# Performance work log

Hardware: AMD Instinct MI355X
Metric: run time of the kernel (lower is better)

The kernel has to match this reference:

```python
"""One inference step (DEPTH layers) of a hybrid chunk-causal streaming encoder.

Per layer: h = RMSNorm(x); ONE combined input projection h @ w_in whose columns are split among
  * head group A (Conformer convolution module, 512 channels): GLU -> causal depthwise conv (width 31)
    -> LayerNorm over channels -> swish
  * head group B (differential attention, 4 heads, q/k head dim 64 per map, value dim 128):
    softmax(q1 k1^T + bias) - lambda * softmax(q2 k2^T + bias) over the block-causal chunk mask,
    T5 relative-position bias (32 buckets, table shared by all layers), per-head RMSNorm * (1 - lambda_init)
  outputs concatenated over groups -> ONE output projection -> residual add;
then h2 = RMSNorm(x); PEER product-key single-neuron expert retrieval (16384 experts, 8 heads, top-16)
-> residual add. A final RMSNorm closes the trunk.

Inputs:
  x_prompt   (BATCH, SEQ, D_MODEL)            first SEQ frames of BATCH new streams (positions 0..SEQ-1)
  x_sample   (DEC_BATCH, DEC_SEQ, D_MODEL)    next frames of DEC_BATCH running streams (positions PAST_LEN..)
  cache_k    (DEPTH, DEC_BATCH, PAST_LEN, N_HEADS, 2, HEAD_DIM)  cached k1/k2 rows
  cache_v    (DEPTH, DEC_BATCH, PAST_LEN, N_HEADS, V_DIM)        cached value rows
  state_conv (DEPTH, DEC_BATCH, CONV_WIDTH-1, C_CONV)            last GLU outputs feeding the depthwise conv
  + weights.
Returns the tuple
  (y_prompt  (BATCH, SEQ, D_MODEL),
   y_sample  (DEC_BATCH, DEC_SEQ, D_MODEL),
   k_prompt  (DEPTH, BATCH, SEQ, N_HEADS, 2, HEAD_DIM),
   v_prompt  (DEPTH, BATCH, SEQ, N_HEADS, V_DIM),
   conv_prompt (DEPTH, BATCH, CONV_WIDTH-1, C_CONV),
   k_sample  (DEPTH, DEC_BATCH, DEC_SEQ, N_HEADS, 2, HEAD_DIM),
   v_sample  (DEPTH, DEC_BATCH, DEC_SEQ, N_HEADS, V_DIM),
   conv_sample (DEPTH, DEC_BATCH, CONV_WIDTH-1, C_CONV)).
"""
import math
import jax, jax.numpy as jnp
from jax import lax

D_MODEL = 1024
BATCH = 16
SEQ = 2048
DEPTH = 1
DEC_BATCH = 8
DEC_SEQ = 64
PAST_LEN = 2048

CHUNK = 64
D_MIX = D_MODEL
C_CONV = D_MIX // 2
CONV_WIDTH = 31
N_HEADS = 4
HEAD_DIM = (D_MIX - C_CONV) // (2 * N_HEADS)
V_DIM = 2 * HEAD_DIM
QK_WIDTH = N_HEADS * 2 * HEAD_DIM
ATTN_WIDTH = N_HEADS * V_DIM
D_IN = 2 * C_CONV + 2 * QK_WIDTH + ATTN_WIDTH
N_BUCKETS = 32
MAX_DISTANCE = 128
Q_BLOCK = 128
N_KEYS = 128
N_EXPERTS = N_KEYS * N_KEYS
R_HEADS = 8
TOPK = 16
D_QUERY = 256
D_HALF = D_QUERY // 2
PEER_BLOCK = 128
EPS = 1e-6
NEG = -1e30


def _lambda_init(layer):
    return 0.8 - 0.6 * math.exp(-0.3 * layer)


def _rmsnorm(x, g):
    xf = x.astype(jnp.float32)
    y = xf * lax.rsqrt(jnp.mean(xf * xf, axis=-1, keepdims=True) + EPS)
    return (y * g.astype(jnp.float32)).astype(x.dtype)


def _rel_bucket(rel):
    nb = N_BUCKETS // 2
    max_exact = nb // 2
    ret = jnp.where(rel > 0, nb, 0)
    n = jnp.abs(rel)
    nf = jnp.maximum(n, 1).astype(jnp.float32)
    large = max_exact + (jnp.log(nf / max_exact) / math.log(MAX_DISTANCE / max_exact)
                         * (nb - max_exact)).astype(jnp.int32)
    large = jnp.minimum(large, nb - 1)
    return ret + jnp.where(n < max_exact, n, large)


def _project(x, g_mix, w_in):
    B, S, _ = x.shape
    z = _rmsnorm(x, g_mix) @ w_in
    glu_in, q, k, v = jnp.split(z, [2 * C_CONV, 2 * C_CONV + QK_WIDTH, 2 * C_CONV + 2 * QK_WIDTH], axis=-1)
    a = glu_in[..., :C_CONV] * jax.nn.sigmoid(glu_in[..., C_CONV:])
    q = q.reshape(B, S, N_HEADS, 2, HEAD_DIM)
    k = k.reshape(B, S, N_HEADS, 2, HEAD_DIM)
    v = v.reshape(B, S, N_HEADS, V_DIM)
    return a, q, k, v


def _conv_branch(a, left, conv_w, conv_b, ln_g, ln_b):
    padded = jnp.concatenate([left, a], axis=1)
    y = lax.conv_general_dilated(padded, conv_w[:, None, :], window_strides=(1,), padding='VALID',
                                 dimension_numbers=('NWC', 'WIO', 'NWC'), feature_group_count=C_CONV)
    yf = (y + conv_b).astype(jnp.float32)
    mu = jnp.mean(yf, axis=-1, keepdims=True)
    var = jnp.mean((yf - mu) ** 2, axis=-1, keepdims=True)
    yn = (yf - mu) * lax.rsqrt(var + EPS) * ln_g.astype(jnp.float32) + ln_b.astype(jnp.float32)
    return jax.nn.silu(yn).astype(a.dtype), padded[:, -(CONV_WIDTH - 1):]


def _diff_attn(q, k, v, q_pos, k_pos, rel_bias, lam):
    logits = jnp.einsum('bqhmd,bkhmd->bhmqk', q, k).astype(jnp.float32) * (HEAD_DIM ** -0.5)
    bias = jnp.moveaxis(rel_bias[_rel_bucket(k_pos[None, :] - q_pos[:, None])].astype(jnp.float32), -1, 0)
    logits = logits + bias[None, :, None]
    mask = (k_pos[None, :] // CHUNK) <= (q_pos[:, None] // CHUNK)
    p = jax.nn.softmax(jnp.where(mask, logits, NEG), axis=-1)
    attn = p[:, :, 0] - lam * p[:, :, 1]
    return jnp.einsum('bhqk,bkhe->bqhe', attn.astype(v.dtype), v)


def _subln(o, g, lambda_init):
    of = o.astype(jnp.float32)
    y = of * lax.rsqrt(jnp.mean(of * of, axis=-1, keepdims=True) + EPS) * g.astype(jnp.float32)
    y = y * (1.0 - lambda_init)
    B, S = o.shape[:2]
    return y.reshape(B, S, ATTN_WIDTH).astype(o.dtype)


def _peer(h, w_query, sub_keys, peer_u, peer_v):
    B, S, D = h.shape
    T = B * S
    n_blk = -(-T // PEER_BLOCK)
    flat = jnp.pad(h.reshape(T, D), ((0, n_blk * PEER_BLOCK - T), (0, 0))).reshape(n_blk, PEER_BLOCK, D)

    def one_block(xb):
        q = (xb @ w_query).reshape(PEER_BLOCK, R_HEADS, 2, D_HALF)
        s = jnp.einsum('trpd,rpnd->trpn', q, sub_keys).astype(jnp.float32)
        s_top, i_top = lax.top_k(s, TOPK)
        cand = s_top[:, :, 0, :, None] + s_top[:, :, 1, None, :]
        cand_idx = i_top[:, :, 0, :, None] * N_KEYS + i_top[:, :, 1, None, :]
        best, pos = lax.top_k(cand.reshape(PEER_BLOCK, R_HEADS, TOPK * TOPK), TOPK)
        idx = jnp.take_along_axis(cand_idx.reshape(PEER_BLOCK, R_HEADS, TOPK * TOPK), pos, axis=-1)
        gate = jax.nn.softmax(best, axis=-1)
        act = jax.nn.gelu(jnp.einsum('trkd,td->trk', peer_u[idx], xb).astype(jnp.float32), approximate=False)
        coef = (gate * act).astype(xb.dtype)
        return jnp.einsum('trk,trkd->td', coef, peer_v[idx])

    out = lax.map(one_block, flat)
    return out.reshape(n_blk * PEER_BLOCK, D)[:T].reshape(B, S, D)


def setup_inputs(seed: int = 0) -> dict:
    key = jax.random.key(seed)
    ks = jax.random.split(key, 24)
    nrm = lambda k, shape, s: jax.random.normal(k, shape, jnp.float32) * s
    return {
        "x_prompt": nrm(ks[0], (BATCH, SEQ, D_MODEL), 1.0),
        "x_sample": nrm(ks[1], (DEC_BATCH, DEC_SEQ, D_MODEL), 1.0),
        "cache_k": nrm(ks[2], (DEPTH, DEC_BATCH, PAST_LEN, N_HEADS, 2, HEAD_DIM), 1.0),
        "cache_v": nrm(ks[3], (DEPTH, DEC_BATCH, PAST_LEN, N_HEADS, V_DIM), 1.0),
        "state_conv": nrm(ks[4], (DEPTH, DEC_BATCH, CONV_WIDTH - 1, C_CONV), 0.5),
        "g_mix": 1.0 + nrm(ks[5], (DEPTH, D_MODEL), 0.02),
        "w_in": nrm(ks[6], (DEPTH, D_MODEL, D_IN), D_MODEL ** -0.5),
        "conv_w": nrm(ks[7], (DEPTH, CONV_WIDTH, C_CONV), CONV_WIDTH ** -0.5),
        "conv_b": nrm(ks[8], (DEPTH, C_CONV), 0.02),
        "conv_ln_g": 1.0 + nrm(ks[9], (DEPTH, C_CONV), 0.02),
        "conv_ln_b": nrm(ks[10], (DEPTH, C_CONV), 0.02),
        "lambda_q1": nrm(ks[11], (DEPTH, HEAD_DIM), 0.1),
        "lambda_k1": nrm(ks[12], (DEPTH, HEAD_DIM), 0.1),
        "lambda_q2": nrm(ks[13], (DEPTH, HEAD_DIM), 0.1),
        "lambda_k2": nrm(ks[14], (DEPTH, HEAD_DIM), 0.1),
        "subln_g": 1.0 + nrm(ks[15], (DEPTH, V_DIM), 0.02),
        "rel_bias": nrm(ks[16], (N_BUCKETS, N_HEADS), 0.5),
        "w_out": nrm(ks[17], (DEPTH, D_MIX, D_MODEL), D_MIX ** -0.5),
        "g_ffn": 1.0 + nrm(ks[18], (DEPTH, D_MODEL), 0.02),
        "w_query": nrm(ks[19], (DEPTH, D_MODEL, R_HEADS * D_QUERY), D_MODEL ** -0.5),
        "sub_keys": nrm(ks[20], (DEPTH, R_HEADS, 2, N_KEYS, D_HALF), D_HALF ** -0.5),
        "peer_u": nrm(ks[21], (DEPTH, N_EXPERTS, D_MODEL), D_MODEL ** -0.5),
        "peer_v": nrm(ks[22], (DEPTH, N_EXPERTS, D_MODEL), 0.25),
        "g_final": 1.0 + nrm(ks[23], (D_MODEL,), 0.02),
    }


def reference(x_prompt, x_sample, cache_k, cache_v, state_conv, g_mix, w_in, conv_w, conv_b,
              conv_ln_g, conv_ln_b, lambda_q1, lambda_k1, lambda_q2, lambda_k2, subln_g, rel_bias,
              w_out, g_ffn, w_query, sub_keys, peer_u, peer_v, g_final):
    B, S, _ = x_prompt.shape
    Bd, Sd, _ = x_sample.shape
    past = cache_k.shape[2]
    pos_p = jnp.arange(S, dtype=jnp.int32)
    pos_s = past + jnp.arange(Sd, dtype=jnp.int32)
    pos_all = jnp.arange(past + Sd, dtype=jnp.int32)

    xp, xs = x_prompt, x_sample
    kp_l, vp_l, cp_l, ks_l, vs_l, cs_l = [], [], [], [], [], []
    for l in range(DEPTH):
        lam_init = _lambda_init(l)
        lam = (jnp.exp(jnp.sum(lambda_q1[l].astype(jnp.float32) * lambda_k1[l].astype(jnp.float32)))
               - jnp.exp(jnp.sum(lambda_q2[l].astype(jnp.float32) * lambda_k2[l].astype(jnp.float32)))
               + lam_init)

        a_p, q_p, k_p, v_p = _project(xp, g_mix[l], w_in[l])
        zero_left = jnp.zeros((B, CONV_WIDTH - 1, C_CONV), a_p.dtype)
        conv_p, tail_p = _conv_branch(a_p, zero_left, conv_w[l], conv_b[l], conv_ln_g[l], conv_ln_b[l])
        outs = []
        for start in range(0, S, Q_BLOCK):
            stop = start + Q_BLOCK
            outs.append(_diff_attn(q_p[:, start:stop], k_p[:, :stop], v_p[:, :stop],
                                   pos_p[start:stop], pos_p[:stop], rel_bias, lam))
        att_p = _subln(jnp.concatenate(outs, axis=1), subln_g[l], lam_init)
        xp = xp + jnp.concatenate([conv_p, att_p], axis=-1) @ w_out[l]
        xp = xp + _peer(_rmsnorm(xp, g_ffn[l]), w_query[l], sub_keys[l], peer_u[l], peer_v[l])

        a_s, q_s, k_s, v_s = _project(xs, g_mix[l], w_in[l])
        conv_s, tail_s = _conv_branch(a_s, state_conv[l], conv_w[l], conv_b[l], conv_ln_g[l], conv_ln_b[l])
        keys = jnp.concatenate([cache_k[l], k_s], axis=1)
        vals = jnp.concatenate([cache_v[l], v_s], axis=1)
        att_s = _subln(_diff_attn(q_s, keys, vals, pos_s, pos_all, rel_bias, lam), subln_g[l], lam_init)
        xs = xs + jnp.concatenate([conv_s, att_s], axis=-1) @ w_out[l]
        xs = xs + _peer(_rmsnorm(xs, g_ffn[l]), w_query[l], sub_keys[l], peer_u[l], peer_v[l])

        kp_l.append(k_p); vp_l.append(v_p); cp_l.append(tail_p)
        ks_l.append(k_s); vs_l.append(v_s); cs_l.append(tail_s)

    y_prompt = _rmsnorm(xp, g_final)
    y_sample = _rmsnorm(xs, g_final)
    return (y_prompt, y_sample, jnp.stack(kp_l), jnp.stack(vp_l), jnp.stack(cp_l),
            jnp.stack(ks_l), jnp.stack(vs_l), jnp.stack(cs_l))
```

## Files before the change

### kernel.hip

```cpp
#include <hip/hip_runtime.h>
#include <hip/hip_cooperative_groups.h>
#include <cstdio>
#include <cstdint>
#include <cmath>
namespace cg = cooperative_groups;
#define CE_(a, b) do { const float t_ = fmaxf(a, b); b = fminf(a, b); a = t_; } while (0)
#define SORT16_DESC(V, O) do { CE_(V[(O)+0], V[(O)+1]); CE_(V[(O)+2], V[(O)+3]); CE_(V[(O)+0], V[(O)+2]); CE_(V[(O)+1], V[(O)+3]); CE_(V[(O)+1], V[(O)+2]); CE_(V[(O)+4], V[(O)+5]); CE_(V[(O)+6], V[(O)+7]); CE_(V[(O)+4], V[(O)+6]); CE_(V[(O)+5], V[(O)+7]); CE_(V[(O)+5], V[(O)+6]); CE_(V[(O)+0], V[(O)+4]); CE_(V[(O)+2], V[(O)+6]); CE_(V[(O)+2], V[(O)+4]); CE_(V[(O)+1], V[(O)+5]); CE_(V[(O)+3], V[(O)+7]); CE_(V[(O)+3], V[(O)+5]); CE_(V[(O)+1], V[(O)+2]); CE_(V[(O)+3], V[(O)+4]); CE_(V[(O)+5], V[(O)+6]); CE_(V[(O)+8], V[(O)+9]); CE_(V[(O)+10], V[(O)+11]); CE_(V[(O)+8], V[(O)+10]); CE_(V[(O)+9], V[(O)+11]); CE_(V[(O)+9], V[(O)+10]); CE_(V[(O)+12], V[(O)+13]); CE_(V[(O)+14], V[(O)+15]); CE_(V[(O)+12], V[(O)+14]); CE_(V[(O)+13], V[(O)+15]); CE_(V[(O)+13], V[(O)+14]); CE_(V[(O)+8], V[(O)+12]); CE_(V[(O)+10], V[(O)+14]); CE_(V[(O)+10], V[(O)+12]); CE_(V[(O)+9], V[(O)+13]); CE_(V[(O)+11], V[(O)+15]); CE_(V[(O)+11], V[(O)+13]); CE_(V[(O)+9], V[(O)+10]); CE_(V[(O)+11], V[(O)+12]); CE_(V[(O)+13], V[(O)+14]); CE_(V[(O)+0], V[(O)+8]); CE_(V[(O)+4], V[(O)+12]); CE_(V[(O)+4], V[(O)+8]); CE_(V[(O)+2], V[(O)+10]); CE_(V[(O)+6], V[(O)+14]); CE_(V[(O)+6], V[(O)+10]); CE_(V[(O)+2], V[(O)+4]); CE_(V[(O)+6], V[(O)+8]); CE_(V[(O)+10], V[(O)+12]); CE_(V[(O)+1], V[(O)+9]); CE_(V[(O)+5], V[(O)+13]); CE_(V[(O)+5], V[(O)+9]); CE_(V[(O)+3], V[(O)+11]); CE_(V[(O)+7], V[(O)+15]); CE_(V[(O)+7], V[(O)+11]); CE_(V[(O)+3], V[(O)+5]); CE_(V[(O)+7], V[(O)+9]); CE_(V[(O)+11], V[(O)+13]); CE_(V[(O)+1], V[(O)+2]); CE_(V[(O)+3], V[(O)+4]); CE_(V[(O)+5], V[(O)+6]); CE_(V[(O)+7], V[(O)+8]); CE_(V[(O)+9], V[(O)+10]); CE_(V[(O)+11], V[(O)+12]); CE_(V[(O)+13], V[(O)+14]); } while (0)
#define BITONIC16_DESC(V, O) do { CE_(V[(O)+0], V[(O)+8]); CE_(V[(O)+1], V[(O)+9]); CE_(V[(O)+2], V[(O)+10]); CE_(V[(O)+3], V[(O)+11]); CE_(V[(O)+4], V[(O)+12]); CE_(V[(O)+5], V[(O)+13]); CE_(V[(O)+6], V[(O)+14]); CE_(V[(O)+7], V[(O)+15]); CE_(V[(O)+0], V[(O)+4]); CE_(V[(O)+1], V[(O)+5]); CE_(V[(O)+2], V[(O)+6]); CE_(V[(O)+3], V[(O)+7]); CE_(V[(O)+8], V[(O)+12]); CE_(V[(O)+9], V[(O)+13]); CE_(V[(O)+10], V[(O)+14]); CE_(V[(O)+11], V[(O)+15]); CE_(V[(O)+0], V[(O)+2]); CE_(V[(O)+1], V[(O)+3]); CE_(V[(O)+4], V[(O)+6]); CE_(V[(O)+5], V[(O)+7]); CE_(V[(O)+8], V[(O)+10]); CE_(V[(O)+9], V[(O)+11]); CE_(V[(O)+12], V[(O)+14]); CE_(V[(O)+13], V[(O)+15]); CE_(V[(O)+0], V[(O)+1]); CE_(V[(O)+2], V[(O)+3]); CE_(V[(O)+4], V[(O)+5]); CE_(V[(O)+6], V[(O)+7]); CE_(V[(O)+8], V[(O)+9]); CE_(V[(O)+10], V[(O)+11]); CE_(V[(O)+12], V[(O)+13]); CE_(V[(O)+14], V[(O)+15]); } while (0)
namespace pg8 {
#define PG8_LAS __attribute__((address_space(3)))
typedef unsigned short bf16_t;
typedef short bf16x8 __attribute__((ext_vector_type(8)));
typedef float f32x4 __attribute__((ext_vector_type(4)));
typedef unsigned u32x4 __attribute__((ext_vector_type(4)));
constexpr int BM = 256, BK = 64, HALF = 128, HTB = HALF * BK * 2  , STAGE_BYTES = 8 * HTB, NXCD = 8, WGM = 8;

__host__ __device__ __forceinline__ int lds_byte(int r, int c) { const int st = (r >> 4) * 2 + (c >> 5), rr = r & 15, cc = c & 31, ob = rr * 64 + cc * 2; return st * 1024 + (ob ^ (((ob >> 9) & 1) << 5)); }
__host__ __device__ __forceinline__ void stage_rc(int b, int& R, int& C) { const int st = b / 1024, sb = b % 1024, swz = sb ^ (((sb >> 9) & 1) << 5); R = (st >> 1) * 16 + swz / 64; C = (st & 1) * 32 + (swz % 64) / 2; }
__host__ __device__ __forceinline__ int perm32(int rho) { const int n = rho >> 4, i = rho & 15; return 8 * (i >> 2) + 4 * n + (i & 3); }

struct Unit { int pm, pn; };
struct Gemm { const bf16_t* A; const bf16_t* Bt; int M, N, K; };

struct StaticOrder {
// ... 311 lines not shown
            asm volatile("s_waitcnt vmcnt(0)" ::: "memory");
        } else {
            XB_SPIN(xb_ld(&bar[XB_XGEN(b.x)]) == gen, bar);
            __builtin_amdgcn_fence(__ATOMIC_ACQUIRE, "agent");
            asm volatile("s_waitcnt vmcnt(0)" ::: "memory");
        }
    }
    __syncthreads();
}


namespace pg8 {
__device__ __forceinline__ u32x2 pack4(f32x4 v) { u32x2 w; w.x = cvt_pk_bf16(v[0], v[1]); w.y = cvt_pk_bf16(v[2], v[3]); return w; }
struct EpiProj {
    static constexpr bool PERM = false, AFTER_DRAIN = false;
    bf16_t* A; bf16_t* Q; bf16_t* KP; bf16_t* VP; bf16_t* KS; bf16_t* VS; float* out;
    __device__ __forceinline__ void operator()(const f32x4 (&acc)[2][2][4][2], const Unit& u, int wr, int wc, int fr, int fq) const {
        const int pn = u.pn;
        const int row0 = u.pm * BM + wr * 64 + fr;
        if (pn < 4) {
#pragma unroll
            for (int ai = 0; ai < 2; ++ai)
#pragma unroll
                for (int m = 0; m < 4; ++m) {
                    const int row = row0 + ai * HALF + m * 16;
                    long toff = -1;
                    if (row < NP) { const int s = row & 2047; if (s >= 2018) toff = OUT_CONVP + ((long)(row >> 11) * 30 + (s - 2018)) * 512; }
                    else { const int rr = row - NP; const int i = rr & 63; if (i >= 34) toff = OUT_CONVS + ((long)(rr >> 6) * 30 + (i - 34)) * 512; }
#pragma unroll
                    for (int n = 0; n < 2; ++n) {
                        const int c = 128 * pn + 32 * wc + 16 * n + 4 * fq;
                        const f32x4 x = acc[ai][0][m][n], g = acc[ai][1][m][n];
                        f32x4 a;
#pragma unroll
                        for (int j = 0; j < 4; ++j) a[j] = x[j] / (1.f + __expf(-g[j]));
                        *(u32x2*)(A + (size_t)row * 512 + c) = pack4(a);
                        if (toff >= 0) *(f32x4*)(out + toff + c) = a;
                    }
                }
        } else {
            const int sec = (pn - 4) >> 1, colbase = ((pn - 4) & 1) * 256;
#pragma unroll
            for (int ai = 0; ai < 2; ++ai)
#pragma unroll
                for (int m = 0; m < 4; ++m) {
                    const int row = row0 + ai * HALF + m * 16;
                    const bool isp = row < NP; const int rr = row - NP;
                    bf16_t* bdst; float* fdst;
                    if (sec == 0) { bdst = Q + (size_t)row * 512; fdst = nullptr; }
                    else if (sec == 1) { bdst = isp ? KP + (size_t)row * 512 : KS + ((size_t)(rr >> 6) * SKV + 2048 + (rr & 63)) * 512; fdst = isp ? out + OUT_KP + (size_t)row * 512 : out + OUT_KS + (size_t)rr * 512; }
                    else { bdst = isp ? VP + (size_t)row * 512 : VS + ((size_t)(rr >> 6) * SKV + 2048 + (rr & 63)) * 512; fdst = isp ? out + OUT_VP + (size_t)row * 512 : out + OUT_VS + (size_t)rr * 512; }
#pragma unroll
                    for (int bj = 0; bj < 2; ++bj)
#pragma unroll
                        for (int n = 0; n < 2; ++n) {
                            const int col = colbase + 128 * bj + 32 * wc + 16 * n + 4 * fq;
                            const f32x4 v = acc[ai][bj][m][n];
                            if (sec == 0) { *(u32x2*)(bdst + col) = pack4(v * QSCALE); }
                            else { *(u32x2*)(bdst + col) = pack4(v); *(f32x4*)(fdst + col) = v; }
                        }
                }
        }
    }
};
struct EpiRes {
    static constexpr bool PERM = false, AFTER_DRAIN = false;
    const float* xp; const float* xs; float* out;
    __device__ __forceinline__ void operator()(const f32x4 (&acc)[2][2][4][2], const Unit& u, int wr, int wc, int fr, int fq) const {
        const int row0 = u.pm * BM + wr * 64 + fr;
#pragma unroll
        for (int ai = 0; ai < 2; ++ai)
#pragma unroll
            for (int m = 0; m < 4; ++m) {
                const int row = row0 + ai * HALF + m * 16;
                const float* xr = row < NP ? xp + (size_t)row * DM : xs + (size_t)(row - NP) * DM;
                float* orow = out + (size_t)row * DM;
#pragma unroll
                for (int bj = 0; bj < 2; ++bj)
#pragma unroll
                    for (int n = 0; n < 2; ++n) {
                        const int col = u.pn * BM + 128 * bj + 32 * wc + 16 * n + 4 * fq;
                        *(f32x4*)(orow + col) = *(const f32x4*)(xr + col) + acc[ai][bj][m][n];
                    }
            }
    }
};
}

__device__ __forceinline__ int winrow(int n) { return n < 1024 ? (256 * ((n & 511) >> 7) + 128 * (n >> 9) + (n & 127)) : n; }
template <bool WIN> __device__ __forceinline__ void transpose_item(const float* W, int K, int N, bf16_t* WT, LAS float* scr, int item, int lane) {
    const int nblk = N / 32, kb = item / nblk, nb = item % nblk, k0 = 64 * kb, n0 = 32 * nb;
#pragma unroll 8
    for (int i = 0; i < 32; ++i) { const int kk = 2 * i + (lane >> 5); scr[kk * 33 + (lane & 31)] = W[(size_t)(k0 + kk) * N + n0 + (lane & 31)]; }
    LDS_WAIT();
    const int c = lane & 7;
#pragma unroll
    for (int j = 0; j < 4; ++j) {
        const int n = (lane >> 3) + 8 * j; const LAS float* s = scr + (8 * c) * 33 + n;
        u32x4 o; o.x = cvtpk(s[0 * 33], s[1 * 33]); o.y = cvtpk(s[2 * 33], s[3 * 33]); o.z = cvtpk(s[4 * 33], s[5 * 33]); o.w = cvtpk(s[6 * 33], s[7 * 33]);
        const int dr = WIN ? winrow(n0 + n) : (n0 + n);
        *(u32x4*)(WT + (size_t)dr * K + k0 + 8 * c) = o;
    }
    LDS_WAIT();
}
__device__ __forceinline__ void cvt_stream(const float* src, bf16_t* dst, size_t n8, size_t gt, size_t ngt) {
    for (size_t i = gt; i < n8; i += ngt) {
        const f32x4 a = *(const f32x4*)(src + i * 8), b = *(const f32x4*)(src + i * 8 + 4);
        u32x4 o; o.x = cvtpk(a[0], a[1]); o.y = cvtpk(a[2], a[3]); o.z = cvtpk(b[0], b[1]); o.w = cvtpk(b[2], b[3]);
        *(u32x4*)(dst + i * 8) = o;
    }
}
__device__ __forceinline__ void cvt_cache(const float* src, bf16_t* dst, size_t gt, size_t ngt) {
    const size_t n8 = (size_t)8 * 2048 * 512 / 8;
    for (size_t i = gt; i < n8; i += ngt) {
        const size_t e = i * 8; const size_t row = e >> 9, col = e & 511; const size_t drow = (row >> 11) * SKV + (row & 2047);
        const f32x4 a = *(const f32x4*)(src + e), b = *(const f32x4*)(src + e + 4);
        u32x4 o; o.x = cvtpk(a[0], a[1]); o.y = cvtpk(a[2], a[3]); o.z = cvtpk(b[0], b[1]); o.w = cvtpk(b[2], b[3]);
        *(u32x4*)(dst + drow * 512 + col) = o;
    }
}
__device__ __forceinline__ void rms_row_bf16(const float* xrow, const float* g, bf16_t* orow, int lane) {
    const f32x4* xr = (const f32x4*)xrow + lane; const f32x4* gr = (const f32x4*)g + lane;
    f32x4 v[4]; float s = 0.f;
#pragma unroll
    for (int j = 0; j < 4; ++j) { v[j] = xr[64 * j]; s += (v[j][0] * v[j][0] + v[j][1] * v[j][1]) + (v[j][2] * v[j][2] + v[j][3] * v[j][3]); }
    const float rstd = 1.f / sqrtf(wave_sum(s) * (1.f / DM) + EPS);
    u32x2* o8 = (u32x2*)orow + lane;
#pragma unroll
    for (int j = 0; j < 4; ++j) { const f32x4 gg = gr[64 * j]; u32x2 w; w.x = cvtpk(v[j][0] * rstd * gg[0], v[j][1] * rstd * gg[1]); w.y = cvtpk(v[j][2] * rstd * gg[2], v[j][3] * rstd * gg[3]); o8[64 * j] = w; }
}

template <bool SLICED> __device__ __forceinline__ void cvt_row_fp8(const float* src, unsigned char* dst_base, int row, float* scale_out, int lane) {
    const f32x4* xr = (const f32x4*)src + lane;
    f32x4 v[4]; float am = 0.f;
#pragma unroll
    for (int j = 0; j < 4; ++j) { v[j] = xr[64 * j]; am = fmaxf(am, fmaxf(fmaxf(fabsf(v[j][0]), fabsf(v[j][1])), fmaxf(fabsf(v[j][2]), fabsf(v[j][3])))); }
#pragma unroll
    for (int o = 1; o < 64; o <<= 1) am = fmaxf(am, __shfl_xor(am, o));
    const float sc = am > 0.f ? am * (1.f / 448.f) : 1.f, inv = 1.f / sc;
#pragma unroll
    for (int j = 0; j < 4; ++j) {
        const int eb = 256 * j + 4 * lane;
        int w = __builtin_amdgcn_cvt_pk_fp8_f32(v[j][0] * inv, v[j][1] * inv, 0, false);
        w = __builtin_amdgcn_cvt_pk_fp8_f32(v[j][2] * inv, v[j][3] * inv, w, true);
        if (SLICED) *(int*)(dst_base + ((size_t)(eb >> 7) * 16384 + row) * 128 + (eb & 127)) = w;
        else *(int*)(dst_base + (size_t)row * DM + 16 * ((eb & 511) >> 3) + (eb & 7) + (eb >= 512 ? 8 : 0)) = w;
    }
    if (lane == 0) *scale_out = sc;
}

__device__ __forceinline__ void phase0(const Params& p, LAS unsigned char* lds, int tid, int lane, int wave) {
    const int gw = blockIdx.x * 8 + wave, NGW = gridDim.x * 8;
    LAS float* scr = (LAS float*)(lds + wave * 16384);
    bf16_t* WINT = (bf16_t*)(p.ws + WS_WINT); bf16_t* WOUTT = (bf16_t*)(p.ws + WS_WOUTT); bf16_t* WQT = (bf16_t*)(p.ws + WS_WQT);
    constexpr int I_IN = 16 * (DIN / 32), I_OUT = 16 * (1024 / 32), I_Q = 16 * (2048 / 32);
    for (int it = gw; it < I_IN + I_OUT + I_Q; it += NGW) {
        int r = it;
        if (r < I_IN) { transpose_item<true>(p.in[6], 1024, DIN, WINT, scr, r, lane); continue; } r -= I_IN;
        if (r < I_OUT) { transpose_item<false>(p.in[17], 1024, 1024, WOUTT, scr, r, lane); continue; } r -= I_OUT;
        transpose_item<false>(p.in[19], 1024, 2048, WQT, scr, r, lane);
    }
    const size_t gt = (size_t)blockIdx.x * 512 + tid, ngt = (size_t)gridDim.x * 512;
    for (int r = gw; r < 2 * 16384; r += NGW) {
        const int tb = r >> 14, e = r & 16383;
        if (tb) cvt_row_fp8<true>(p.in[22] + (size_t)e * DM, p.ws + WS_PV8, e, (float*)(p.ws + WS_SCV) + e, lane);
        else cvt_row_fp8<true>(p.in[21] + (size_t)e * DM, p.ws + WS_PU8, e, (float*)(p.ws + WS_SCU) + e, lane);
    }
    cvt_stream(p.in[20], (bf16_t*)(p.ws + WS_SK), (size_t)16 * 128 * 128 / 8, gt, ngt);
    cvt_cache(p.in[2], (bf16_t*)(p.ws + WS_KS), gt, ngt);
    cvt_cache(p.in[3], (bf16_t*)(p.ws + WS_VS), gt, ngt);
    bf16_t* H = (bf16_t*)(p.ws + WS_H);
    for (int m = gw; m < NT; m += NGW) {
        const float* xr = m < NP ? p.in[0] + (size_t)m * DM : p.in[1] + (size_t)(m - NP) * DM;
        rms_row_bf16(xr, p.in[5], H + (size_t)m * DM, lane);
    }
}

namespace att {
constexpr int KPITCH = 272, VPITCH = 320;
constexpr int L_KV = 0, KV_BYTES = 64 * KPITCH + 64 * VPITCH  , L_X = 0  , L_BIAS = BIAS_OFF, L_CA = 0  , L_CW = 94 * 1024  ;
static_assert(4 * 4096 * 4 <= 2 * KV_BYTES && 2 * KV_BYTES <= L_CW && L_CW + 31 * 1024 <= RING_BYTES, "attention LDS map");

__device__ __forceinline__ int rel_bucket(int rel) {
    const int ret = rel > 0 ? 16 : 0; const int n = rel < 0 ? -rel : rel; int v;
    if (n < 8) v = n; else if (n < 12) v = 8; else if (n < 16) v = 9; else if (n < 23) v = 10; else if (n < 32) v = 11;
    else if (n < 46) v = 12; else if (n < 64) v = 13; else if (n < 91) v = 14; else v = 15;
    return ret + v;
}
typedef short v4i16_t __attribute__((ext_vector_type(4)));
__device__ __forceinline__ s16x4 vtr(const LAS unsigned char* p) { return __builtin_bit_cast(s16x4, __builtin_amdgcn_ds_read_tr16_b64_v4i16((LAS v4i16_t*)p)); }
__device__ __forceinline__ f32x16 mfma32(bf16x8 a, bf16x8 b, f32x16 c) { return __builtin_amdgcn_mfma_f32_32x32x16_bf16(a, b, c, 0, 0, 0); }

__device__ __forceinline__ void attn_unit(const Params& p, LAS unsigned char* lds, int kind, int bb, int h, int qblk, float lam, int tid, int lane, int wid) {
    const bf16_t* Q = (const bf16_t*)(p.ws + WS_Q);
    const bf16_t* Kb = kind == 0 ? (const bf16_t*)(p.ws + WS_KP) + (size_t)bb * 2048 * 512 + h * 128 : (const bf16_t*)(p.ws + WS_KS) + (size_t)bb * SKV * 512 + h * 128;
    const bf16_t* Vb = kind == 0 ? (const bf16_t*)(p.ws + WS_VP) + (size_t)bb * 2048 * 512 + h * 128 : (const bf16_t*)(p.ws + WS_VS) + (size_t)bb * SKV * 512 + h * 128;
    bf16_t* MIX = (bf16_t*)(p.ws + WS_MIX);
    const int qrow0 = kind == 0 ? bb * 2048 + qblk * 128 : NP + bb * 64;
    const int qpos0 = kind == 0 ? qblk * 128 : 2048;
    const int ntiles = kind == 0 ? 2 * qblk + 2 : 33;
    const int rg = wid & 3, map = wid >> 2, r32 = lane & 31, hi = lane >> 5;
    const bool active = kind == 0 ? true : (rg < 2);
    const int cw = kind == 0 ? 2 * qblk + (rg >> 1) : 32;
    const int qw0 = qpos0 + 32 * rg;
    const int qabs = qw0 + r32;

    bf16x8 qf[4];
    if (active) {
        const bf16_t* qp = Q + (size_t)(qrow0 + 32 * rg + r32) * 512 + h * 128 + map * 64 + 8 * hi;
#pragma unroll
        for (int s = 0; s < 4; ++s) qf[s] = *(const bf16x8*)(qp + 16 * s);
    } else {
#pragma unroll
        for (int s = 0; s < 4; ++s) qf[s] = (bf16x8){0, 0, 0, 0, 0, 0, 0, 0};
    }
    float m = -1e30f, l = 0.f;
    f32x16 o[4];
#pragma unroll
    for (int mt = 0; mt < 4; ++mt)
#pragma unroll
        for (int r = 0; r < 16; ++r) o[mt][r] = 0.f;

    const int srow0 = tid >> 4, sch = tid & 15;
    const LAS float* btab = (const LAS float*)(lds + L_BIAS) + h * 320;
    const float biasfar = btab[0];
    const int vlane = (4 * hi + ((lane & 15) >> 2)) * VPITCH + (16 * ((lane >> 4) & 1) + 4 * (lane & 3)) * 2;
    u32x4 kA[2], vA[2], kB[2], vB[2];
#define ATT_LOAD(KR, VR, T) do { _Pragma("unroll") for (int i_ = 0; i_ < 2; ++i_) { const size_t off_ = (size_t)((T) * 64 + srow0 + 32 * i_) * 512 + sch * 8; KR[i_] = *(const u32x4*)(Kb + off_); VR[i_] = *(const u32x4*)(Vb + off_); } } while (0)
#define ATT_STORE(KR, VR, BUF) do { _Pragma("unroll") for (int i_ = 0; i_ < 2; ++i_) { \
        *(LAS u32x4*)(lds + L_KV + (BUF) * KV_BYTES + (srow0 + 32 * i_) * KPITCH + sch * 16) = KR[i_]; \
        *(LAS u32x4*)(lds + L_KV + (BUF) * KV_BYTES + 64 * KPITCH + (srow0 + 32 * i_) * VPITCH + sch * 16) = VR[i_]; } } while (0)
    auto compute = [&](int t, int buf) {
        const LAS unsigned char* kbuf = lds + L_KV + buf * KV_BYTES;
        const LAS unsigned char* vbuf = kbuf + 64 * KPITCH;
        f32x16 p0, p1;
        const int kabs0 = t * 64;
        if (kabs0 + 63 - qw0 > -128) {
            const LAS float* bt = btab + (kabs0 - qabs + 256 + 4 * hi);
#pragma unroll
            for (int r = 0; r < 16; ++r) { p0[r] = bt[(r & 3) + 8 * (r >> 2)]; p1[r] = bt[32 + (r & 3) + 8 * (r >> 2)]; }
        } else {
#pragma unroll
            for (int r = 0; r < 16; ++r) { p0[r] = biasfar; p1[r] = biasfar; }
        }
        const LAS unsigned char* kb = kbuf + r32 * KPITCH + (map * 8 + hi) * 16;
#pragma unroll
        for (int s = 0; s < 4; ++s) {
            const bf16x8 a0 = *(const LAS bf16x8*)(kb + s * 32), a1 = *(const LAS bf16x8*)(kb + 32 * KPITCH + s * 32);
            p0 = mfma32(a0, qf[s], p0); p1 = mfma32(a1, qf[s], p1);
        }
        __builtin_amdgcn_sched_barrier(0);
        float mx = fmaxf(p0[0], p1[0]);
#pragma unroll
        for (int r = 1; r < 16; ++r) mx = fmaxf(mx, fmaxf(p0[r], p1[r]));
        mx = fmaxf(mx, __shfl_xor(mx, 32));
        const float mn = fmaxf(m, mx);
        const float alpha = __builtin_amdgcn_exp2f(m - mn);
        m = mn;
        float rs = 0.f;
#pragma unroll
        for (int r = 0; r < 16; ++r) { p0[r] = __builtin_amdgcn_exp2f(p0[r] - mn); p1[r] = __builtin_amdgcn_exp2f(p1[r] - mn); rs += p0[r] + p1[r]; }
        l = l * alpha + rs;
#pragma unroll
        for (int mt = 0; mt < 4; ++mt)
#pragma unroll
            for (int r = 0; r < 16; ++r) o[mt][r] *= alpha;
        __builtin_amdgcn_sched_barrier(0);
#pragma unroll
        for (int t2 = 0; t2 < 2; ++t2)
#pragma unroll
            for (int s = 0; s < 2; ++s) {
                u32x4 bw;
                if (t2 == 0) { bw.x = cvtpk(p0[8 * s + 0], p0[8 * s + 1]); bw.y = cvtpk(p0[8 * s + 2], p0[8 * s + 3]); bw.z = cvtpk(p0[8 * s + 4], p0[8 * s + 5]); bw.w = cvtpk(p0[8 * s + 6], p0[8 * s + 7]); }
                else { bw.x = cvtpk(p1[8 * s + 0], p1[8 * s + 1]); bw.y = cvtpk(p1[8 * s + 2], p1[8 * s + 3]); bw.z = cvtpk(p1[8 * s + 4], p1[8 * s + 5]); bw.w = cvtpk(p1[8 * s + 6], p1[8 * s + 7]); }
                const bf16x8 B = __builtin_bit_cast(bf16x8, bw);
                const LAS unsigned char* vb = vbuf + vlane + (32 * t2 + 16 * s) * VPITCH;
#pragma unroll
                for (int mt = 0; mt < 4; ++mt) {
                    const s16x4 lo = vtr(vb + mt * 64), hi8 = vtr(vb + mt * 64 + 8 * VPITCH);
                    const bf16x8 A = (bf16x8){lo[0], lo[1], lo[2], lo[3], hi8[0], hi8[1], hi8[2], hi8[3]};
                    o[mt] = mfma32(A, B, o[mt]);
                }
            }
    };
    ATT_LOAD(kA, vA, 0);
    if (ntiles > 1) ATT_LOAD(kB, vB, 1);
    ATT_STORE(kA, vA, 0);
    if (ntiles > 2) ATT_LOAD(kA, vA, 2);
    __syncthreads();
    for (int t = 0; t < ntiles; t += 2) {
        if (t + 1 < ntiles) { ATT_STORE(kB, vB, 1); if (t + 3 < ntiles) ATT_LOAD(kB, vB, t + 3); }
        if (active && t <= cw) compute(t, 0);
        __syncthreads();
        if (t + 1 >= ntiles) break;
        if (t + 2 < ntiles) { ATT_STORE(kA, vA, 0); if (t + 4 < ntiles) ATT_LOAD(kA, vA, t + 4); }
        if (active && t + 1 <= cw) compute(t + 1, 1);
        __syncthreads();
    }
#undef ATT_LOAD
#undef ATT_STORE
    l += __shfl_xor(l, 32);
    const float inv = 1.f / l;
    LAS float* X = (LAS float*)(lds + L_X) + rg * 4096;
    if (active && map == 1) {
        const float sc = -lam * inv;
#pragma unroll
        for (int mt = 0; mt < 4; ++mt)
#pragma unroll
            for (int r = 0; r < 16; ++r) X[(mt * 16 + r) * 64 + lane] = o[mt][r] * sc;
    }
    __syncthreads();
    if (active && map == 0) {
        float ss = 0.f;
#pragma unroll
        for (int mt = 0; mt < 4; ++mt)
#pragma unroll
            for (int r = 0; r < 16; ++r) { const float v = o[mt][r] * inv + X[(mt * 16 + r) * 64 + lane]; o[mt][r] = v; ss += v * v; }
        ss += __shfl_xor(ss, 32);
        const float rsn = 0.8f / sqrtf(ss * (1.f / 128.f) + EPS);
        bf16_t* orow = MIX + (size_t)(qrow0 + 32 * rg + r32) * 1024 + 512 + h * 128;
        const float* sg = p.in[15];
#pragma unroll
        for (int mt = 0; mt < 4; ++mt)
#pragma unroll
            for (int g4 = 0; g4 < 4; ++g4) {
                const int e = 32 * mt + 8 * g4 + 4 * hi;
                const f32x4 gg = *(const f32x4*)(sg + e);
// ... 204 lines not shown
    const f32x2 c4 = __builtin_amdgcn_cvt_pk_f32_fp8(q.z, false), c5 = __builtin_amdgcn_cvt_pk_f32_fp8(q.z, true), c6 = __builtin_amdgcn_cvt_pk_f32_fp8(q.w, false), c7 = __builtin_amdgcn_cvt_pk_f32_fp8(q.w, true);
    f[0] = c0.x; f[1] = c0.y; f[2] = c1.x; f[3] = c1.y; f[4] = c2.x; f[5] = c2.y; f[6] = c3.x; f[7] = c3.y;
    f[8] = c4.x; f[9] = c4.y; f[10] = c5.x; f[11] = c5.y; f[12] = c6.x; f[13] = c6.y; f[14] = c7.x; f[15] = c7.y;
}
__device__ __forceinline__ void slice_group(int& x, int& gwx, int& nwx, int wave) {
    x = blockIdx.x & 7; const int nbx = ((int)gridDim.x - x + 7) >> 3; gwx = ((int)blockIdx.x >> 3) * 8 + wave; nwx = nbx * 8;
}
__device__ __forceinline__ void phase5u(const Params& p, LAS unsigned char* lds, int lane, int wave) {
    int x, gwx, nwx; slice_group(x, gwx, nwx, wave);
    const unsigned char* PU8 = p.ws + WS_PU8 + (size_t)x * 16384 * 128;
    const bf16_t* H2 = (const bf16_t*)(p.ws + WS_H2) + 128 * x;
    const int* IDX = (const int*)(p.ws + WS_IDX); float* PACT = (float*)(p.ws + WS_PACT) + (size_t)x * NT * 128;
    LAS int* l_idx = (LAS int*)(lds + wave * 512);
    const int g = lane >> 3, sub = lane & 7;
    const unsigned char* rowp = PU8 + sub * 16;
    int r_idxA = 0, r_idxB = 0;
    u32x4 hA0, hA1, hB0, hB1; hA0 = hA1 = hB0 = hB1 = (u32x4){0u, 0u, 0u, 0u};
    u32x4 qA[16], qB[16];
#define P5U_LOADIDX(T) do { if ((T) < NT) { r_idxA = IDX[(size_t)(T) * 128 + lane]; r_idxB = IDX[(size_t)(T) * 128 + 64 + lane]; } } while (0)
#define P5U_ISSUE(Q, H0, H1, T) do { if ((T) < NT) { l_idx[lane] = r_idxA; l_idx[64 + lane] = r_idxB; \
        H0 = *(const u32x4*)(H2 + (size_t)(T) * DM + 16 * sub); H1 = *(const u32x4*)(H2 + (size_t)(T) * DM + 16 * sub + 8); \
        _Pragma("unroll") for (int q_ = 0; q_ < 4; ++q_) { const u32x4 iv = *(const LAS u32x4*)(l_idx + 16 * g + 4 * q_); \
            Q[4 * q_] = *(const u32x4*)(rowp + (size_t)iv.x * 128); Q[4 * q_ + 1] = *(const u32x4*)(rowp + (size_t)iv.y * 128); \
            Q[4 * q_ + 2] = *(const u32x4*)(rowp + (size_t)iv.z * 128); Q[4 * q_ + 3] = *(const u32x4*)(rowp + (size_t)iv.w * 128); } } } while (0)
#define P5U_COMPUTE(Q, H0, H1, T) do { \
        f32x2 hf[8]; \
        hf[0] = (f32x2){bflo(H0.x), bfhi(H0.x)}; hf[1] = (f32x2){bflo(H0.y), bfhi(H0.y)}; hf[2] = (f32x2){bflo(H0.z), bfhi(H0.z)}; hf[3] = (f32x2){bflo(H0.w), bfhi(H0.w)}; \
        hf[4] = (f32x2){bflo(H1.x), bfhi(H1.x)}; hf[5] = (f32x2){bflo(H1.y), bfhi(H1.y)}; hf[6] = (f32x2){bflo(H1.z), bfhi(H1.z)}; hf[7] = (f32x2){bflo(H1.w), bfhi(H1.w)}; \
        float resA = 0.f, resB = 0.f; \
        _Pragma("unroll") for (int i = 0; i < 16; ++i) { \
            f32x2 s2 = __builtin_amdgcn_cvt_pk_f32_fp8(Q[i].x, false) * hf[0]; \
            s2 = __builtin_elementwise_fma(__builtin_amdgcn_cvt_pk_f32_fp8(Q[i].x, true), hf[1], s2); \
            s2 = __builtin_elementwise_fma(__builtin_amdgcn_cvt_pk_f32_fp8(Q[i].y, false), hf[2], s2); \
            s2 = __builtin_elementwise_fma(__builtin_amdgcn_cvt_pk_f32_fp8(Q[i].y, true), hf[3], s2); \
            s2 = __builtin_elementwise_fma(__builtin_amdgcn_cvt_pk_f32_fp8(Q[i].z, false), hf[4], s2); \
            s2 = __builtin_elementwise_fma(__builtin_amdgcn_cvt_pk_f32_fp8(Q[i].z, true), hf[5], s2); \
            s2 = __builtin_elementwise_fma(__builtin_amdgcn_cvt_pk_f32_fp8(Q[i].w, false), hf[6], s2); \
            s2 = __builtin_elementwise_fma(__builtin_amdgcn_cvt_pk_f32_fp8(Q[i].w, true), hf[7], s2); \
            float sr = s2.x + s2.y; \
            DPP_ADD(sr, 0xB1); DPP_ADD(sr, 0x4E); DPP_ADD(sr, 0x141); \
            if (i < 8) resA = (sub == i) ? sr : resA; else resB = (sub == i - 8) ? sr : resB; } \
        PACT[(size_t)(T) * 128 + 16 * g + sub] = resA; PACT[(size_t)(T) * 128 + 16 * g + 8 + sub] = resB; } while (0)
    int tok = gwx;
    P5U_LOADIDX(tok);
    P5U_ISSUE(qA, hA0, hA1, tok);
    P5U_LOADIDX(tok + nwx);
    for (; tok < NT; tok += 2 * nwx) {
        P5U_ISSUE(qB, hB0, hB1, tok + nwx);
        P5U_LOADIDX(tok + 2 * nwx);
        P5U_COMPUTE(qA, hA0, hA1, tok);
        if (tok + nwx >= NT) break;
        P5U_ISSUE(qA, hA0, hA1, tok + 2 * nwx);
        P5U_LOADIDX(tok + 3 * nwx);
        P5U_COMPUTE(qB, hB0, hB1, tok + nwx);
    }
#undef P5U_LOADIDX
#undef P5U_ISSUE
#undef P5U_COMPUTE
}
__device__ __forceinline__ void phase5c(const Params& p, int tid) {
    const float* PACT = (const float*)(p.ws + WS_PACT); const float* SCU = (const float*)(p.ws + WS_SCU); const float* SCV = (const float*)(p.ws + WS_SCV);
    const int* IDX = (const int*)(p.ws + WS_IDX); const float* GATE = (const float*)(p.ws + WS_GATE); float* COEF = (float*)(p.ws + WS_COEF);
    const size_t n = (size_t)NT * 128;
    for (size_t it = (size_t)blockIdx.x * 512 + tid; it < n; it += (size_t)gridDim.x * 512) {
        float a = 0.f;
#pragma unroll
        for (int xx = 0; xx < 8; ++xx) a += PACT[(size_t)xx * n + it];
        const int e = IDX[it];
        COEF[it] = GATE[it] * gelu_erf(a * SCU[e]) * SCV[e];
    }
}

constexpr int P5V_LDS_PER_WAVE = 1024 + 8 * 136 * 4;
__device__ __forceinline__ void phase5v(const Params& p, LAS unsigned char* lds, int lane, int wave) {
    int x, gwx, nwx; slice_group(x, gwx, nwx, wave);
    const unsigned char* PV8 = p.ws + WS_PV8 + (size_t)x * 16384 * 128;
    const int* IDX = (const int*)(p.ws + WS_IDX); const float* COEF = (const float*)(p.ws + WS_COEF);
    LAS int* l_idx = (LAS int*)(lds + wave * P5V_LDS_PER_WAVE); LAS float* l_cf = (LAS float*)(l_idx + 128); LAS float* red = l_cf + 128;
    const int g = lane >> 3, sub = lane & 7;
    const unsigned char* rowp = PV8 + sub * 16;
    const int c1 = 16 * (lane & 7) + (lane >> 3);
    int r_idxA = 0, r_idxB = 0; float r_cA = 0.f, r_cB = 0.f;
    u32x4 qA[16], qB[16]; f32x4 cfA[4], cfB[4]; float xA0 = 0.f, xA1 = 0.f, xB0 = 0.f, xB1 = 0.f;
#define P5V_LOADIDX(T) do { if ((T) < NT) { r_idxA = IDX[(size_t)(T) * 128 + lane]; r_idxB = IDX[(size_t)(T) * 128 + 64 + lane]; r_cA = COEF[(size_t)(T) * 128 + lane]; r_cB = COEF[(size_t)(T) * 128 + 64 + lane]; } } while (0)
#define P5V_ISSUE(Q, CF, X0, X1, T) do { if ((T) < NT) { l_idx[lane] = r_idxA; l_idx[64 + lane] = r_idxB; l_cf[lane] = r_cA; l_cf[64 + lane] = r_cB; \
        { const float* xr_ = p.out + (size_t)(T) * DM + 128 * x; X0 = xr_[c1]; X1 = xr_[c1 + 8]; } \
        _Pragma("unroll") for (int q_ = 0; q_ < 4; ++q_) { const u32x4 iv = *(const LAS u32x4*)(l_idx + 16 * g + 4 * q_); CF[q_] = *(const LAS f32x4*)(l_cf + 16 * g + 4 * q_); \
            Q[4 * q_] = *(const u32x4*)(rowp + (size_t)iv.x * 128); Q[4 * q_ + 1] = *(const u32x4*)(rowp + (size_t)iv.y * 128); \
            Q[4 * q_ + 2] = *(const u32x4*)(rowp + (size_t)iv.z * 128); Q[4 * q_ + 3] = *(const u32x4*)(rowp + (size_t)iv.w * 128); } } } while (0)
#define P5V_COMPUTE(Q, CF, X0, X1, T) do { \
        f32x2 acc[8]; \
        _Pragma("unroll") for (int j = 0; j < 8; ++j) acc[j] = (f32x2){0.f, 0.f}; \
        _Pragma("unroll") for (int i = 0; i < 16; ++i) { \
            const float cs_ = CF[i >> 2][i & 3]; const f32x2 c2 = (f32x2){cs_, cs_}; \
            acc[0] = __builtin_elementwise_fma(__builtin_amdgcn_cvt_pk_f32_fp8(Q[i].x, false), c2, acc[0]); \
            acc[1] = __builtin_elementwise_fma(__builtin_amdgcn_cvt_pk_f32_fp8(Q[i].x, true), c2, acc[1]); \
            acc[2] = __builtin_elementwise_fma(__builtin_amdgcn_cvt_pk_f32_fp8(Q[i].y, false), c2, acc[2]); \
            acc[3] = __builtin_elementwise_fma(__builtin_amdgcn_cvt_pk_f32_fp8(Q[i].y, true), c2, acc[3]); \
            acc[4] = __builtin_elementwise_fma(__builtin_amdgcn_cvt_pk_f32_fp8(Q[i].z, false), c2, acc[4]); \
            acc[5] = __builtin_elementwise_fma(__builtin_amdgcn_cvt_pk_f32_fp8(Q[i].z, true), c2, acc[5]); \
            acc[6] = __builtin_elementwise_fma(__builtin_amdgcn_cvt_pk_f32_fp8(Q[i].w, false), c2, acc[6]); \
            acc[7] = __builtin_elementwise_fma(__builtin_amdgcn_cvt_pk_f32_fp8(Q[i].w, true), c2, acc[7]); } \
        _Pragma("unroll") for (int j = 0; j < 8; ++j) { red[g * 136 + (2 * j) * 8 + sub] = acc[j].x; red[g * 136 + (2 * j + 1) * 8 + sub] = acc[j].y; } \
        float s1 = X0, s2_ = X1; \
        _Pragma("unroll") for (int gg = 0; gg < 8; ++gg) { s1 += red[gg * 136 + lane]; s2_ += red[gg * 136 + 64 + lane]; } \
        { float* xr_ = p.out + (size_t)(T) * DM + 128 * x; xr_[c1] = s1; xr_[c1 + 8] = s2_; } } while (0)
    int tok = gwx;
    P5V_LOADIDX(tok);
    P5V_ISSUE(qA, cfA, xA0, xA1, tok);
    P5V_LOADIDX(tok + nwx);
    for (; tok < NT; tok += 2 * nwx) {
        P5V_ISSUE(qB, cfB, xB0, xB1, tok + nwx);
        P5V_LOADIDX(tok + 2 * nwx);
        P5V_COMPUTE(qA, cfA, xA0, xA1, tok);
        if (tok + nwx >= NT) break;
        P5V_ISSUE(qA, cfA, xA0, xA1, tok + 2 * nwx);
        P5V_LOADIDX(tok + 3 * nwx);
        P5V_COMPUTE(qB, cfB, xB0, xB1, tok + nwx);
    }
#undef P5V_LOADIDX
#undef P5V_ISSUE
#undef P5V_COMPUTE
}

__device__ __forceinline__ void phase6(const Params& p, int lane, int wave) {
    const int gw = blockIdx.x * 8 + wave, NGW = gridDim.x * 8;
    const f32x4* gr = (const f32x4*)p.in[23] + lane;
    for (int m = gw; m < NT; m += NGW) {
        f32x4* xr = (f32x4*)(p.out + (size_t)m * DM) + lane;
        f32x4 v[4]; float s = 0.f;
#pragma unroll
        for (int j = 0; j < 4; ++j) { v[j] = xr[64 * j]; s += (v[j][0] * v[j][0] + v[j][1] * v[j][1]) + (v[j][2] * v[j][2] + v[j][3] * v[j][3]); }
        const float rstd = 1.f / sqrtf(wave_total(s) * (1.f / DM) + EPS);
#pragma unroll
        for (int j = 0; j < 4; ++j) xr[64 * j] = v[j] * rstd * gr[64 * j];
    }
}

__global__ void __launch_bounds__(512, 2) fwd_megakernel(Params p) {
    extern __shared__ __attribute__((aligned(16))) unsigned char lds_raw[];
    LAS unsigned char* lds = (LAS unsigned char*)lds_raw;
    cg::grid_group grid = cg::this_grid();
    const int tid = threadIdx.x, lane = tid & 63, wave = __builtin_amdgcn_readfirstlane(tid >> 6);
    const int G = gridDim.x;
    volatile LAS unsigned* MISC = (volatile LAS unsigned*)(lds + MISC_OFF);
    if (tid < 32) MISC[tid] = 0u;
    __syncthreads();
    XcdBarrier bar = xcd_barrier_post((unsigned*)(p.ws + WS_CTL) + 4096, MISC + 8);
#define GSYNC() xcd_barrier(bar)

#ifndef RPT_MASK
#define RPT_MASK 0
#endif
#define RPT(bit) for (int rpt_ = 0; rpt_ < (((RPT_MASK) >> (bit)) & 1) + 1; ++rpt_)
    RPT(0) { phase0(p, lds, tid, lane, wave); grid.sync(); }
    RPT(1) {
        pg8::Gemm g{(const bf16_t*)(p.ws + WS_H), (const bf16_t*)(p.ws + WS_WINT), NT, DIN, 1024};
        pg8::StaticOrder S; S.init(NT, DIN, G, (int)blockIdx.x);
        pg8::EpiProj E{(bf16_t*)(p.ws + WS_A), (bf16_t*)(p.ws + WS_Q), (bf16_t*)(p.ws + WS_KP), (bf16_t*)(p.ws + WS_VP), (bf16_t*)(p.ws + WS_KS), (bf16_t*)(p.ws + WS_VS), p.out};
        pg8::gemm_phase<pg8::EpiProj, pg8::StaticOrder, true, true>(lds, g, S, E);
        GSYNC();
    }
    #ifndef P2MODE
#define P2MODE 0
#endif
    RPT(2) { att::phase2(p, lds, tid, lane, wave, rpt_, (((RPT_MASK) >> 2) & 1) && rpt_ == 0 ? P2MODE : 0); GSYNC(); }
    RPT(3) {
        pg8::Gemm g{(const bf16_t*)(p.ws + WS_MIX), (const bf16_t*)(p.ws + WS_WOUTT), NT, 1024, 1024};
        pg8::StaticOrder S; S.init(NT, 1024, G, (int)blockIdx.x);
        pg8::EpiRes E{p.in[0], p.in[1], p.out};
        pg8::gemm_phase<pg8::EpiRes, pg8::StaticOrder, true, true>(lds, g, S, E);
        GSYNC();
    }
    RPT(4) { phase3b(p, lane, wave); GSYNC(); }
    RPT(5) {
        pg8::Gemm g{(const bf16_t*)(p.ws + WS_H2), (const bf16_t*)(p.ws + WS_WQT), NT, 2048, 1024};
        pg8::StaticOrder S; S.init(NT, 2048, G, (int)blockIdx.x);
        pg8::EpiBf16<0> E{(bf16_t*)(p.ws + WS_QP), 2048, nullptr, 0, 0, 1.f};
        pg8::gemm_phase<pg8::EpiBf16<0>, pg8::StaticOrder, true, true>(lds, g, S, E);
        GSYNC();
    }
    RPT(6) { phase4b(p, lds, tid, lane, wave); GSYNC(); }
    RPT(7) { phase5a(p, tid); GSYNC(); }
    RPT(8) { phase5u(p, lds, lane, wave); GSYNC(); }
    phase5c(p, tid);
    GSYNC();
    phase5v(p, lds, lane, wave);
    GSYNC();
    phase6(p, lane, wave);
}

extern "C" void kernel_launch(void* const* d_in, const int* in_sizes, int n_in, void* d_out, int out_size, void* d_ws, size_t ws_size, hipStream_t stream) {
    static int grid = 0;
    if (grid == 0) {
        if (n_in != 24 || out_size != (int)OUT_TOTAL || ws_size < WS_END) { fprintf(stderr, "kernel_launch: unexpected shapes: n_in %d out %d ws %zu (need %zu)\n", n_in, out_size, ws_size, (size_t)WS_END); grid = -1; return; }
        int dev = 0, cus = 0, per_cu = 0;
        (void)hipGetDevice(&dev);
        (void)hipDeviceGetAttribute(&cus, hipDeviceAttributeMultiprocessorCount, dev);
        if (hipFuncSetAttribute((const void*)fwd_megakernel, hipFuncAttributeMaxDynamicSharedMemorySize, LDS_BYTES) != hipSuccess) { fprintf(stderr, "kernel_launch: hipFuncSetAttribute failed\n"); grid = -1; return; }
        if (hipOccupancyMaxActiveBlocksPerMultiprocessor(&per_cu, (const void*)fwd_megakernel, 512, LDS_BYTES) != hipSuccess || per_cu < 1) { fprintf(stderr, "kernel_launch: occupancy query gave %d\n", per_cu); per_cu = 1; }
        (void)hipGetLastError();
        grid = cus * 1;
        if (per_cu < 1) grid = -1;
    }
    if (grid < 0) return;
    (void)hipMemsetAsync((char*)d_ws + WS_CTL, 0, CTL_BYTES, stream);
    Params p{};
    for (int i = 0; i < 24; ++i) p.in[i] = (const float*)d_in[i];
    p.out = (float*)d_out; p.ws = (unsigned char*)d_ws;
    void* args[] = {&p};
    hipError_t e = hipLaunchCooperativeKernel((const void*)fwd_megakernel, dim3(grid), dim3(512), args, LDS_BYTES, stream);
    if (e != hipSuccess) fprintf(stderr, "cooperative launch failed: %s (grid %d)\n", hipGetErrorString(e), grid);
}
```

Baseline: 1.906 ms.

## Defer non-critical weight and cache conversions into projection GEMM tail

Phase 0 now does only the w_in transpose and the input RMSNorm. The KV-cache conversion, the w_out and w_query transposes, the sub-key conversion and the PEER fp8 quantization move into a new prep_late routine. That routine runs after the input-projection GEMM, on the blocks that have one fewer tile in the last GEMM wave, before the phase barrier. The goal is to shorten the critical path before the first GEMM and fill the tail imbalance of that GEMM with prep work. The risk is that the prep work now lengthens the phase-1 barrier if it outweighs the idle tail, and that cache rows are written after the projection epilogue writes its own rows to the same buffers. The RPT macro also becomes a no-loop form when no repeat mask is set.

```diff
diff --git a/kernel.hip b/kernel.hip
--- a/kernel.hip
+++ b/kernel.hip
@@ -487,27 +487,32 @@
 __device__ __forceinline__ void phase0(const Params& p, LAS unsigned char* lds, int tid, int lane, int wave) {
     const int gw = blockIdx.x * 8 + wave, NGW = gridDim.x * 8;
     LAS float* scr = (LAS float*)(lds + wave * 16384);
-    bf16_t* WINT = (bf16_t*)(p.ws + WS_WINT); bf16_t* WOUTT = (bf16_t*)(p.ws + WS_WOUTT); bf16_t* WQT = (bf16_t*)(p.ws + WS_WQT);
-    constexpr int I_IN = 16 * (DIN / 32), I_OUT = 16 * (1024 / 32), I_Q = 16 * (2048 / 32);
-    for (int it = gw; it < I_IN + I_OUT + I_Q; it += NGW) {
-        int r = it;
-        if (r < I_IN) { transpose_item<true>(p.in[6], 1024, DIN, WINT, scr, r, lane); continue; } r -= I_IN;
-        if (r < I_OUT) { transpose_item<false>(p.in[17], 1024, 1024, WOUTT, scr, r, lane); continue; } r -= I_OUT;
-        transpose_item<false>(p.in[19], 1024, 2048, WQT, scr, r, lane);
-    }
-    const size_t gt = (size_t)blockIdx.x * 512 + tid, ngt = (size_t)gridDim.x * 512;
+    bf16_t* WINT = (bf16_t*)(p.ws + WS_WINT);
+    constexpr int I_IN = 16 * (DIN / 32);
+    for (int it = gw; it < I_IN; it += NGW) transpose_item<true>(p.in[6], 1024, DIN, WINT, scr, it, lane);
+    bf16_t* H = (bf16_t*)(p.ws + WS_H);
+    for (int m = gw; m < NT; m += NGW) {
+        const float* xr = m < NP ? p.in[0] + (size_t)m * DM : p.in[1] + (size_t)(m - NP) * DM;
+        rms_row_bf16(xr, p.in[5], H + (size_t)m * DM, lane);
+    }
+}
+__device__ __forceinline__ void prep_late(const Params& p, LAS unsigned char* lds, int tid, int lane, int wave, int rank, int nparts) {
+    const int gw = rank * 8 + wave, NGW = nparts * 8;
+    LAS float* scr = (LAS float*)(lds + wave * 16384);
+    const size_t gt = (size_t)rank * 512 + tid, ngt = (size_t)nparts * 512;
+    cvt_cache(p.in[2], (bf16_t*)(p.ws + WS_KS), gt, ngt);
+    cvt_cache(p.in[3], (bf16_t*)(p.ws + WS_VS), gt, ngt);
+    bf16_t* WOUTT = (bf16_t*)(p.ws + WS_WOUTT); bf16_t* WQT = (bf16_t*)(p.ws + WS_WQT);
+    constexpr int I_OUT = 16 * (1024 / 32), I_Q = 16 * (2048 / 32);
+    for (int it = gw; it < I_OUT + I_Q; it += NGW) {
+        if (it < I_OUT) transpose_item<false>(p.in[17], 1024, 1024, WOUTT, scr, it, lane);
+        else transpose_item<false>(p.in[19], 1024, 2048, WQT, scr, it - I_OUT, lane);
+    }
+    cvt_stream(p.in[20], (bf16_t*)(p.ws + WS_SK), (size_t)16 * 128 * 128 / 8, gt, ngt);
     for (int r = gw; r < 2 * 16384; r += NGW) {
         const int tb = r >> 14, e = r & 16383;
         if (tb) cvt_row_fp8<true>(p.in[22] + (size_t)e * DM, p.ws + WS_PV8, e, (float*)(p.ws + WS_SCV) + e, lane);
         else cvt_row_fp8<true>(p.in[21] + (size_t)e * DM, p.ws + WS_PU8, e, (float*)(p.ws + WS_SCU) + e, lane);
-    }
-    cvt_stream(p.in[20], (bf16_t*)(p.ws + WS_SK), (size_t)16 * 128 * 128 / 8, gt, ngt);
-    cvt_cache(p.in[2], (bf16_t*)(p.ws + WS_KS), gt, ngt);
-    cvt_cache(p.in[3], (bf16_t*)(p.ws + WS_VS), gt, ngt);
-    bf16_t* H = (bf16_t*)(p.ws + WS_H);
-    for (int m = gw; m < NT; m += NGW) {
-        const float* xr = m < NP ? p.in[0] + (size_t)m * DM : p.in[1] + (size_t)(m - NP) * DM;
-        rms_row_bf16(xr, p.in[5], H + (size_t)m * DM, lane);
     }
 }
 
@@ -1018,13 +1023,22 @@
 #ifndef RPT_MASK
 #define RPT_MASK 0
 #endif
+#if RPT_MASK
 #define RPT(bit) for (int rpt_ = 0; rpt_ < (((RPT_MASK) >> (bit)) & 1) + 1; ++rpt_)
+#else
+#define RPT(bit) if (constexpr int rpt_ = 0; true)
+#endif
     RPT(0) { phase0(p, lds, tid, lane, wave); grid.sync(); }
     RPT(1) {
         pg8::Gemm g{(const bf16_t*)(p.ws + WS_H), (const bf16_t*)(p.ws + WS_WINT), NT, DIN, 1024};
         pg8::StaticOrder S; S.init(NT, DIN, G, (int)blockIdx.x);
         pg8::EpiProj E{(bf16_t*)(p.ws + WS_A), (bf16_t*)(p.ws + WS_Q), (bf16_t*)(p.ws + WS_KP), (bf16_t*)(p.ws + WS_VP), (bf16_t*)(p.ws + WS_KS), (bf16_t*)(p.ws + WS_VS), p.out};
         pg8::gemm_phase<pg8::EpiProj, pg8::StaticOrder, true, true>(lds, g, S, E);
+        {
+            const int nwg = (NT / 256) * (DIN / 256), rem = nwg % G, c = (int)blockIdx.x;
+            if (rem == 0) prep_late(p, lds, tid, lane, wave, c, G);
+            else if (c >= rem) prep_late(p, lds, tid, lane, wave, c - rem, G - rem);
+        }
         GSYNC();
     }
     #ifndef P2MODE
```

Result: faster. 1.828 ms (-4.1%).
